# Kernel tuning notes

Measured on AMD Instinct MI355X. Metric: run time of the kernel, lower is better.

Reference implementation:

```python
"""Bidirectional hybrid encoder block: parallel gMLP-style chunked spatial-gating mixer and
differential-attention mixer, each widened with a SiLU gate path, merged by per-channel
sigmoid gates (Griffin-style), one output projection, sandwich RMSNorm.

Inputs:  x (BATCH, SEQ, D_MODEL) float32 plus per-layer parameters stacked over DEPTH.
Output:  (BATCH, SEQ, D_MODEL) float32.
"""
import math
import jax, jax.numpy as jnp
from jax import lax
import numpy as np

D_MODEL = 1024
BATCH = 32
SEQ = 2048
DEPTH = 1

GM_HEADS = 8
GM_HEAD_DIM = 128
GM_WIDTH = GM_HEADS * GM_HEAD_DIM
CHUNK = 128
DA_HEADS = 8
DA_QK_DIM = 64
DA_V_DIM = 2 * DA_QK_DIM
DA_WIDTH = DA_HEADS * DA_V_DIM
DA_QK_WIDTH = DA_HEADS * 2 * DA_QK_DIM
ROPE_THETA = 10000.0
Q_BLOCK = 128
EPS = 1e-6

SPLITS = [GM_WIDTH, GM_WIDTH, GM_WIDTH,
          DA_QK_WIDTH, DA_QK_WIDTH, DA_WIDTH, DA_WIDTH,
          D_MODEL, D_MODEL]
D_IN = sum(SPLITS)
SPLIT_POINTS = [int(s) for s in np.cumsum(SPLITS)[:-1]]


def rmsnorm(x, g):
    xf = x.astype(jnp.float32)
    out = xf * lax.rsqrt(jnp.mean(xf * xf, axis=-1, keepdims=True) + EPS)
    return (out * g.astype(jnp.float32)).astype(x.dtype)


def layernorm(x, g, b):
    xf = x.astype(jnp.float32)
    mu = jnp.mean(xf, axis=-1, keepdims=True)
    var = jnp.mean(jnp.square(xf - mu), axis=-1, keepdims=True)
    out = (xf - mu) * lax.rsqrt(var + EPS) * g.astype(jnp.float32) + b.astype(jnp.float32)
    return out.astype(x.dtype)


def rope(x, cos, sin):
    half = x.shape[-1] // 2
    x1, x2 = x[..., :half], x[..., half:]
    cos = cos.astype(x.dtype)
    sin = sin.astype(x.dtype)
    return jnp.concatenate([x1 * cos - x2 * sin, x2 * cos + x1 * sin], axis=-1)


def gmlp_branch(u, v, ln_g, ln_b, ws, bs):
    B, S, _ = v.shape
    nc = S // CHUNK
    vn = layernorm(v, ln_g, ln_b).reshape(B, nc, CHUNK, GM_HEADS, GM_HEAD_DIM)
    sv = jnp.einsum('hij,bcjhd->bcihd', ws.astype(v.dtype), vn)
    sv = sv + bs.T.astype(v.dtype)[None, None, :, :, None]
    return u * sv.reshape(B, S, GM_WIDTH)


def diff_attention(q, k, v, lq1, lk1, lq2, lk2, subln_g, lam_init, cos, sin):
    B, S, _ = q.shape
    q = q.reshape(B, S, DA_HEADS, 2, DA_QK_DIM)
    k = k.reshape(B, S, DA_HEADS, 2, DA_QK_DIM)
    v = v.reshape(B, S, DA_HEADS, DA_V_DIM)
    scale = DA_QK_DIM ** -0.5
    q1 = rope(q[..., 0, :], cos, sin) * scale
    q2 = rope(q[..., 1, :], cos, sin) * scale
    k1 = rope(k[..., 0, :], cos, sin)
    k2 = rope(k[..., 1, :], cos, sin)
    lam = (jnp.exp(jnp.sum(lq1.astype(jnp.float32) * lk1.astype(jnp.float32)))
           - jnp.exp(jnp.sum(lq2.astype(jnp.float32) * lk2.astype(jnp.float32)))
           + lam_init)
    nb = S // Q_BLOCK
    q1b = q1.reshape(B, nb, Q_BLOCK, DA_HEADS, DA_QK_DIM).transpose(1, 0, 2, 3, 4)
    q2b = q2.reshape(B, nb, Q_BLOCK, DA_HEADS, DA_QK_DIM).transpose(1, 0, 2, 3, 4)

    def block(args):
        a1, a2 = args
        p1 = jax.nn.softmax(jnp.einsum('bqhd,bkhd->bhqk', a1, k1).astype(jnp.float32), axis=-1)
        p2 = jax.nn.softmax(jnp.einsum('bqhd,bkhd->bhqk', a2, k2).astype(jnp.float32), axis=-1)
        attn = (p1 - lam * p2).astype(v.dtype)
        return jnp.einsum('bhqk,bkhe->bqhe', attn, v)

    o = lax.map(block, (q1b, q2b))
    o = o.transpose(1, 0, 2, 3, 4).reshape(B, S, DA_HEADS, DA_V_DIM)
    o = rmsnorm(o, subln_g) * jnp.asarray(1.0 - lam_init, dtype=o.dtype)
    return o.reshape(B, S, DA_WIDTH)


def setup_inputs(seed: int = 0) -> dict:
    key = jax.random.key(seed)
    ks = jax.random.split(key, 16)
    f32 = jnp.float32
    n = lambda k, shape: jax.random.normal(k, shape, dtype=f32)
    return {
        "x": n(ks[0], (BATCH, SEQ, D_MODEL)),
        "ln_pre_g": 1.0 + 0.05 * n(ks[1], (DEPTH, D_MODEL)),
        "w_in": n(ks[2], (DEPTH, D_MODEL, D_IN)) * D_MODEL ** -0.5,
        "gm_ln_g": 1.0 + 0.05 * n(ks[3], (DEPTH, GM_WIDTH)),
        "gm_ln_b": 0.05 * n(ks[4], (DEPTH, GM_WIDTH)),
        "gm_ws": n(ks[5], (DEPTH, GM_HEADS, CHUNK, CHUNK)) * CHUNK ** -0.5,
        "gm_bs": 1.0 + 0.1 * n(ks[6], (DEPTH, GM_HEADS, CHUNK)),
        "lambda_q1": 0.1 * n(ks[7], (DEPTH, DA_QK_DIM)),
        "lambda_k1": 0.1 * n(ks[8], (DEPTH, DA_QK_DIM)),
        "lambda_q2": 0.1 * n(ks[9], (DEPTH, DA_QK_DIM)),
        "lambda_k2": 0.1 * n(ks[10], (DEPTH, DA_QK_DIM)),
        "da_subln_g": 1.0 + 0.05 * n(ks[11], (DEPTH, DA_V_DIM)),
        "w_branch_a": n(ks[12], (DEPTH, GM_WIDTH, D_MODEL)) * GM_WIDTH ** -0.5,
        "w_branch_b": n(ks[13], (DEPTH, DA_WIDTH, D_MODEL)) * DA_WIDTH ** -0.5,
        "w_out": n(ks[14], (DEPTH, D_MODEL, D_MODEL)) * D_MODEL ** -0.5,
        "ln_post_g": 1.0 + 0.05 * n(ks[15], (DEPTH, D_MODEL)),
    }


def reference(x, ln_pre_g, w_in, gm_ln_g, gm_ln_b, gm_ws, gm_bs, lambda_q1, lambda_k1,
              lambda_q2, lambda_k2, da_subln_g, w_branch_a, w_branch_b, w_out, ln_post_g):
    S = x.shape[1]
    pos = jnp.arange(S, dtype=jnp.float32)
    inv_freq = 1.0 / (ROPE_THETA ** (jnp.arange(0, DA_QK_DIM, 2, dtype=jnp.float32) / DA_QK_DIM))
    ang = pos[:, None] * inv_freq[None, :]
    cos = jnp.cos(ang)[:, None, :]
    sin = jnp.sin(ang)[:, None, :]
    for l in range(DEPTH):
        lam_init = 0.8 - 0.6 * math.exp(-0.3 * l)
        h = rmsnorm(x, ln_pre_g[l])
        proj = jnp.einsum('bsd,de->bse', h, w_in[l])
        u, v, za, q, k, vv, zb, ga, gb = jnp.split(proj, SPLIT_POINTS, axis=-1)
        ya = gmlp_branch(u, v, gm_ln_g[l], gm_ln_b[l], gm_ws[l], gm_bs[l]) * jax.nn.silu(za)
        yb = diff_attention(q, k, vv, lambda_q1[l], lambda_k1[l], lambda_q2[l], lambda_k2[l],
                            da_subln_g[l], lam_init, cos, sin) * jax.nn.silu(zb)
        merged = (jax.nn.sigmoid(ga) * jnp.einsum('bse,ed->bsd', ya, w_branch_a[l])
                  + jax.nn.sigmoid(gb) * jnp.einsum('bse,ed->bsd', yb, w_branch_b[l]))
        out = jnp.einsum('bsd,de->bse', merged, w_out[l])
        x = x + rmsnorm(out, ln_post_g[l])
    return x
```

## Files before the change

kernel.hip:

```cpp
#include <hip/hip_runtime.h>
#include <hip/hip_cooperative_groups.h>
#include <cstdio>
#include <cstdint>
namespace cg = cooperative_groups;
namespace pg8 {
#define PG8_LAS __attribute__((address_space(3)))
typedef unsigned short bf16_t;
typedef short bf16x8 __attribute__((ext_vector_type(8)));
typedef float f32x4 __attribute__((ext_vector_type(4)));
typedef unsigned u32x4 __attribute__((ext_vector_type(4)));
constexpr int BM = 256, BK = 64, HALF = 128, HTB = HALF * BK * 2  , STAGE_BYTES = 8 * HTB, NXCD = 8, WGM = 8;

__host__ __device__ __forceinline__ int lds_byte(int r, int c) { const int st = (r >> 4) * 2 + (c >> 5), rr = r & 15, cc = c & 31, ob = rr * 64 + cc * 2; return st * 1024 + (ob ^ (((ob >> 9) & 1) << 5)); }
__host__ __device__ __forceinline__ void stage_rc(int b, int& R, int& C) { const int st = b / 1024, sb = b % 1024, swz = sb ^ (((sb >> 9) & 1) << 5); R = (st >> 1) * 16 + swz / 64; C = (st & 1) * 32 + (swz % 64) / 2; }
__host__ __device__ __forceinline__ int perm32(int rho) { const int n = rho >> 4, i = rho & 15; return 8 * (i >> 2) + 4 * n + (i & 3); }

struct Unit { int pm, pn; };
struct Gemm { const bf16_t* A; const bf16_t* Bt; int M, N, K; };

struct StaticOrder {
    int nM, nN, nwg, G, c;
    __host__ __device__ void init(int M, int N, int G_, int c_) { nM = M / BM; nN = N / BM; nwg = nM * nN; G = G_; c = c_; }
    __host__ __device__ bool next(int i, Unit& u) const {
        const long L = (long)i * G + c; if (L >= nwg) return false;
        int wgid = (int)L; { const int q = nwg / NXCD, r = nwg % NXCD, xcd = wgid % NXCD, off = wgid / NXCD; wgid = (xcd < r ? xcd * (q + 1) : r * (q + 1) + (xcd - r) * q) + off; }
        const int nig = WGM * nN, gid = wgid / nig, fm = gid * WGM, gsz = (nM - fm) < WGM ? (nM - fm) : WGM;
        u.pm = fm + ((wgid % nig) % gsz); u.pn = (wgid % nig) / gsz; return true;
    }
    __device__ __forceinline__ void a_ready(const Unit&) const {}
    __device__ __forceinline__ void done(const Unit&) const {}
};

template <class Epi, class Sched, bool ALIGN_EPI = false, bool SP2 = false>
__device__ __forceinline__ void gemm_phase(PG8_LAS unsigned char* lds, const Gemm g, const Sched& S, const Epi& E) {
    int tid_l = threadIdx.x; asm volatile("" : "+v"(tid_l));
    const int tid = tid_l, wid = __builtin_amdgcn_readfirstlane(tid >> 6), lane = tid & 63, wr = wid >> 2, wc = wid & 3, fr = lane & 15, fq = lane >> 4;
    const int K = g.K, nt = K / BK;
    unsigned voffA[2], voffB[2];
#pragma unroll
    for (int i = 0; i < 2; ++i) { int R, C; stage_rc(tid * 16 + i * 8192, R, C); const int Rb = Epi::PERM ? ((R & ~31) + perm32(R & 31)) : R;
        voffA[i] = (unsigned)(R * K + C) * 2u; voffB[i] = (unsigned)(Rb * K + C) * 2u; }
    const size_t kstep = (size_t)(BK * 2);
    const size_t hstep = (size_t)HALF * K * 2;
    const size_t tstep = 2 * hstep;
    const unsigned ldsw = (unsigned)wid * 1024u;
    const int aoff = lds_byte(wr * 64 + fr, fq * 8), boff = lds_byte(wc * 32 + fr, fq * 8);
#define PG8_SA(b, h) (((b) * 2 + (h)) * HTB)
#define PG8_SB(b, h) ((4 + (b) * 2 + (h)) * HTB)
#define PG8_STAGE(bufoff, gbase, voff) do { _Pragma("unroll") for (int _i = 0; _i < 2; ++_i) \
        __builtin_amdgcn_global_load_lds((const unsigned*)((const char*)(gbase) + (voff)[_i]), (PG8_LAS unsigned*)(lds + (bufoff) + ldsw + _i * 8192), 16, 0, 0); } while (0)
#define PG8_LDA(dst, b, h) do { _Pragma("unroll") for (int m = 0; m < 4; ++m) _Pragma("unroll") for (int k = 0; k < 2; ++k) dst[m][k] = *(const PG8_LAS bf16x8*)(lds + PG8_SA(b, h) + aoff + m * 2048 + k * 1024); } while (0)
#define PG8_LDB(dst, b, h) do { _Pragma("unroll") for (int n = 0; n < 2; ++n) _Pragma("unroll") for (int k = 0; k < 2; ++k) dst[n][k] = *(const PG8_LAS bf16x8*)(lds + PG8_SB(b, h) + boff + n * 2048 + k * 1024); } while (0)
#define PG8_MMA(ai, bj, At, Bt) do { __builtin_amdgcn_s_setprio(1); _Pragma("unroll") for (int m = 0; m < 4; ++m) _Pragma("unroll") for (int n = 0; n < 2; ++n) _Pragma("unroll") for (int k = 0; k < 2; ++k) \
        acc[ai][bj][m][n] = __builtin_amdgcn_mfma_f32_16x16x32_bf16(Bt[n][k], At[m][k], acc[ai][bj][m][n], 0, 0, 0); __builtin_amdgcn_s_setprio(0); } while (0)
#define PG8_WAIT_V(n) asm volatile("s_waitcnt vmcnt(" #n ")" ::: "memory")
#define PG8_WAIT_L(n) asm volatile("s_waitcnt lgkmcnt(" #n ")" ::: "memory")
#define PG8_BAR __builtin_amdgcn_s_barrier()
#define PG8_SCHED __builtin_amdgcn_sched_barrier(0)
    Unit cur, nxt; int ui = 0;
    if (!S.next(0, cur)) return;
    f32x4 acc[2][2][4][2];
#pragma unroll
    for (int a = 0; a < 2; ++a)
#pragma unroll
        for (int b = 0; b < 2; ++b)
#pragma unroll
            for (int m = 0; m < 4; ++m)
#pragma unroll
                for (int n = 0; n < 2; ++n) acc[a][b][m][n] = (f32x4){0.f, 0.f, 0.f, 0.f};
    bf16x8 At[4][2], B0[2][2], B1[2][2];
    const char* cA = (const char*)g.A + (size_t)cur.pm * tstep; const char* cB = (const char*)g.Bt + (size_t)cur.pn * tstep;
    S.a_ready(cur);
    if constexpr (SP2) {
        PG8_STAGE(PG8_SB(0, 0), cB, voffB); PG8_STAGE(PG8_SB(0, 1), cB + hstep, voffB); PG8_STAGE(PG8_SA(0, 0), cA, voffA); PG8_STAGE(PG8_SA(0, 1), cA + hstep, voffA);
        if (wr == 1) PG8_BAR;
        PG8_WAIT_V(2); PG8_BAR;
        PG8_STAGE(PG8_SB(1, 0), cB + kstep, voffB); PG8_STAGE(PG8_SA(1, 0), cA + kstep, voffA); PG8_STAGE(PG8_SB(1, 1), cB + hstep + kstep, voffB);
        PG8_WAIT_V(6); PG8_BAR;
    } else {
        PG8_STAGE(PG8_SB(0, 0), cB, voffB); PG8_STAGE(PG8_SA(0, 0), cA, voffA); PG8_STAGE(PG8_SB(0, 1), cB + hstep, voffB); PG8_STAGE(PG8_SA(0, 1), cA + hstep, voffA);
        if (wr == 1) PG8_BAR;
        PG8_WAIT_V(4); PG8_BAR;
        PG8_STAGE(PG8_SB(1, 0), cB + kstep, voffB); PG8_STAGE(PG8_SA(1, 0), cA + kstep, voffA); PG8_STAGE(PG8_SB(1, 1), cB + hstep + kstep, voffB);
        PG8_WAIT_V(6); PG8_BAR;
    }
    for (;;) {
        const bool has_next = S.next(ui + 1, nxt);
        const char* nA = has_next ? (const char*)g.A + (size_t)nxt.pm * tstep : cA; const char* nB = has_next ? (const char*)g.Bt + (size_t)nxt.pn * tstep : cB;
        for (int t = 0; t < nt; t += 2) {
            const bool last = (t == nt - 2);
            const char* a1 = cA + (size_t)(t + 1) * kstep;
            const char* a2 = last ? nA : cA + (size_t)(t + 2) * kstep; const char* b2 = last ? nB : cB + (size_t)(t + 2) * kstep;
            const char* a3 = a2 + kstep; const char* b3 = b2 + kstep;
            if (last && has_next) S.a_ready(nxt);
            if constexpr (SP2) {
            PG8_LDB(B0, 0, 0); PG8_LDB(B1, 0, 1); PG8_SCHED; PG8_LDA(At, 0, 0); PG8_STAGE(PG8_SA(1, 1), a1 + hstep, voffA);
            PG8_WAIT_V(8); PG8_WAIT_L(0); PG8_BAR; PG8_MMA(0, 0, At, B0); PG8_MMA(0, 1, At, B1); PG8_BAR; PG8_SCHED;
            PG8_LDA(At, 0, 1); PG8_STAGE(PG8_SB(0, 0), b2, voffB); PG8_STAGE(PG8_SB(0, 1), b2 + hstep, voffB); PG8_STAGE(PG8_SA(0, 0), a2, voffA);
            PG8_WAIT_V(8); PG8_WAIT_L(0); PG8_BAR; PG8_MMA(1, 0, At, B0); PG8_MMA(1, 1, At, B1); PG8_BAR; PG8_SCHED;
            PG8_LDB(B0, 1, 0); PG8_LDB(B1, 1, 1); PG8_SCHED; PG8_LDA(At, 1, 0); PG8_STAGE(PG8_SA(0, 1), a2 + hstep, voffA);
            PG8_WAIT_V(8); PG8_WAIT_L(0); PG8_BAR; PG8_MMA(0, 0, At, B0); PG8_MMA(0, 1, At, B1); PG8_BAR; PG8_SCHED;
            PG8_LDA(At, 1, 1); PG8_STAGE(PG8_SB(1, 0), b3, voffB); PG8_STAGE(PG8_SB(1, 1), b3 + hstep, voffB); PG8_STAGE(PG8_SA(1, 0), a3, voffA);
            PG8_WAIT_V(8); PG8_WAIT_L(0); PG8_BAR; PG8_MMA(1, 0, At, B0); PG8_MMA(1, 1, At, B1); PG8_BAR; PG8_SCHED;
            } else {
            PG8_LDB(B0, 0, 0); PG8_SCHED; PG8_LDA(At, 0, 0); PG8_STAGE(PG8_SA(1, 1), a1 + hstep, voffA);
            PG8_WAIT_L(8); PG8_BAR; PG8_WAIT_L(0); PG8_MMA(0, 0, At, B0); PG8_BAR; PG8_SCHED;
            PG8_LDB(B1, 0, 1); PG8_STAGE(PG8_SB(0, 0), b2, voffB);
            PG8_BAR; PG8_WAIT_L(0); PG8_MMA(0, 1, At, B1); PG8_BAR;
            PG8_LDA(At, 0, 1); PG8_STAGE(PG8_SA(0, 0), a2, voffA);
            PG8_BAR; PG8_WAIT_L(0); PG8_MMA(1, 0, At, B0); PG8_BAR; PG8_SCHED;
            PG8_STAGE(PG8_SB(0, 1), b2 + hstep, voffB);
            PG8_WAIT_V(6); PG8_BAR; PG8_MMA(1, 1, At, B1); PG8_BAR;
            PG8_LDB(B0, 1, 0); PG8_SCHED; PG8_LDA(At, 1, 0); PG8_STAGE(PG8_SA(0, 1), a2 + hstep, voffA);
            PG8_WAIT_L(8); PG8_BAR; PG8_WAIT_L(0); PG8_MMA(0, 0, At, B0); PG8_BAR; PG8_SCHED;
            PG8_LDB(B1, 1, 1); PG8_STAGE(PG8_SB(1, 0), b3, voffB);
            PG8_BAR; PG8_WAIT_L(0); PG8_MMA(0, 1, At, B1); PG8_BAR;
            PG8_LDA(At, 1, 1); PG8_STAGE(PG8_SA(1, 0), a3, voffA);
            PG8_BAR; PG8_WAIT_L(0); PG8_MMA(1, 0, At, B0); PG8_BAR; PG8_SCHED;
            PG8_STAGE(PG8_SB(1, 1), b3 + hstep, voffB);
            PG8_WAIT_V(6); PG8_BAR; PG8_MMA(1, 1, At, B1); PG8_BAR;
            }
        }
        if constexpr (ALIGN_EPI) { if (wr == 0) PG8_BAR; }
        if constexpr (!Epi::AFTER_DRAIN) { E(acc, cur, wr, wc, fr, fq); S.done(cur); }
        if (!has_next) break;
#pragma unroll
        for (int a = 0; a < 2; ++a)
#pragma unroll
            for (int b = 0; b < 2; ++b)
#pragma unroll
                for (int m = 0; m < 4; ++m)
#pragma unroll
                    for (int n = 0; n < 2; ++n) acc[a][b][m][n] = (f32x4){0.f, 0.f, 0.f, 0.f};
        cur = nxt; cA = nA; cB = nB; ++ui;
        if constexpr (ALIGN_EPI) { if (wr == 1) PG8_BAR; }
    }
    PG8_WAIT_V(0);
    if constexpr (!ALIGN_EPI) { if (wr == 0) PG8_BAR; }
    PG8_BAR;
    if constexpr (Epi::AFTER_DRAIN) { E.fused(acc, cur, wr, wc, fr, fq, lds, wid, lane); S.done(cur); }
#undef PG8_SA
#undef PG8_SB
#undef PG8_STAGE
#undef PG8_LDA
#undef PG8_LDB
#undef PG8_MMA
#undef PG8_WAIT_V
#undef PG8_WAIT_L
#undef PG8_BAR
#undef PG8_SCHED
}
}
#ifndef MK_N_LAUNCHES
#define MK_N_LAUNCHES 1
#endif
#define LAS __attribute__((address_space(3)))
using pg8::bf16_t; using pg8::bf16x8; using pg8::f32x4; using pg8::u32x4;
typedef float f32x16 __attribute__((ext_vector_type(16)));
typedef unsigned u32x2 __attribute__((ext_vector_type(2)));

constexpr int DMOD = 1024, SEQ = 2048, NB = 32, MTOT = NB * SEQ, BPG = 8, MG = BPG * SEQ, NGROUP = NB / BPG;
constexpr int NMAIN = 8192;
constexpr float EPS = 1e-6f;
constexpr float C2 = 0.125f * 1.4426950408889634f;
constexpr float LAM_INIT = 0.2f;
constexpr size_t MiB = 1u << 20;
constexpr size_t WS_WMAIN = 1 * MiB, WS_WVV = 17 * MiB, WS_WA = 19 * MiB, WS_WB = 21 * MiB, WS_WOUT = 23 * MiB, WS_GMWS = 25 * MiB,
                 WS_ROPE = 25 * MiB + 256 * 1024, WS_LNSUM = 26 * MiB, WS_ROWSS = 26 * MiB + 512 * 1024, WS_XN = 32 * MiB,
                 WS_PROJ = 160 * MiB, SEG_BYTES = 32 * MiB, WS_VT = 416 * MiB, WS_YA = 448 * MiB, WS_YB = 480 * MiB,
                 WS_TMP = 512 * MiB, WS_MERGED = 576 * MiB, WS_END = 608 * MiB;
constexpr size_t SEG_ELEMS = (size_t)MG * 1024;
enum { SEG_U = 0, SEG_V = 1, SEG_ZA = 2, SEG_Q = 3, SEG_K = 4, SEG_ZB = 5, SEG_GA = 6, SEG_GB = 7 };
constexpr int LDS_BYTES = 147456;

__device__ __forceinline__ unsigned pkbf(float lo, float hi) {
    typedef float f2 __attribute__((ext_vector_type(2))); typedef __bf16 b2 __attribute__((ext_vector_type(2)));
    f2 v = {lo, hi}; b2 b = __builtin_convertvector(v, b2); return __builtin_bit_cast(unsigned, b);
}
__device__ __forceinline__ float bflo(unsigned w) { return __uint_as_float(w << 16); }
__device__ __forceinline__ float bfhi(unsigned w) { return __uint_as_float(w & 0xffff0000u); }
__device__ __forceinline__ u32x4 pack8(f32x4 a, f32x4 b) { u32x4 w; w.x = pkbf(a[0], a[1]); w.y = pkbf(a[2], a[3]); w.z = pkbf(b[0], b[1]); w.w = pkbf(b[2], b[3]); return w; }
__device__ __forceinline__ float sigm(float x) { return __builtin_amdgcn_rcpf(1.f + __expf(-x)); }
__device__ __forceinline__ float wave_sum(float v) {
#pragma unroll
    for (int o = 1; o < 64; o <<= 1) v += __shfl_xor(v, o);
    return v;
}

struct EpiProj {
    static constexpr bool PERM = true, AFTER_DRAIN = false;
    bf16_t* base; const float* rope; float* lnsum;
    __device__ __forceinline__ void operator()(const f32x4 (&acc)[2][2][4][2], const pg8::Unit& u, int wr, int wc, int fr, int fq) const {
        const int seg = u.pn >> 2;
        bf16_t* O = base + (size_t)seg * SEG_ELEMS;
        const int col0 = (u.pn & 3) * 256 + wc * 32 + 8 * fq;
        const int row0 = u.pm * 256 + wr * 64 + fr;
        const int mode = (seg == SEG_ZA || seg == SEG_ZB) ? 1 : (seg >= SEG_GA ? 2 : ((seg == SEG_Q || seg == SEG_K) ? 3 : (seg == SEG_V ? 4 : 0)));
        const float qs = (seg == SEG_Q) ? C2 : 1.f;
#pragma unroll
        for (int ai = 0; ai < 2; ++ai)
#pragma unroll
            for (int m = 0; m < 4; ++m) {
                const int row = row0 + ai * 128 + m * 16;
                f32x4 cs0 = {1.f, 0.f, 1.f, 0.f}, cs1 = cs0;
                if (mode == 3) { const float* rp = rope + ((size_t)(row & (SEQ - 1)) * 32 + ((wc & 1) * 16 + 4 * fq)) * 2; cs0 = *(const f32x4*)rp; cs1 = *(const f32x4*)(rp + 4); }
                float s = 0.f, q = 0.f;
#pragma unroll
                for (int bj = 0; bj < 2; ++bj) {
                    f32x4 v0 = acc[ai][bj][m][0], v1 = acc[ai][bj][m][1];
                    if (mode == 1) {
#pragma unroll
                        for (int e = 0; e < 4; ++e) { v0[e] = v0[e] * sigm(v0[e]); v1[e] = v1[e] * sigm(v1[e]); }
                    } else if (mode == 2) {
#pragma unroll
                        for (int e = 0; e < 4; ++e) { v0[e] = sigm(v0[e]); v1[e] = sigm(v1[e]); }
                    } else if (mode == 3) {
                        f32x4 a, b;
                        a[0] = (v0[0] * cs0[0] - v0[1] * cs0[1]) * qs; a[1] = (v0[1] * cs0[0] + v0[0] * cs0[1]) * qs;
                        a[2] = (v0[2] * cs0[2] - v0[3] * cs0[3]) * qs; a[3] = (v0[3] * cs0[2] + v0[2] * cs0[3]) * qs;
                        b[0] = (v1[0] * cs1[0] - v1[1] * cs1[1]) * qs; b[1] = (v1[1] * cs1[0] + v1[0] * cs1[1]) * qs;
                        b[2] = (v1[2] * cs1[2] - v1[3] * cs1[3]) * qs; b[3] = (v1[3] * cs1[2] + v1[2] * cs1[3]) * qs;
                        v0 = a; v1 = b;
                    } else if (mode == 4) {
#pragma unroll
                        for (int e = 0; e < 4; ++e) { s += v0[e] + v1[e]; q += v0[e] * v0[e] + v1[e] * v1[e]; }
                    }
                    *(u32x4*)(O + (size_t)row * 1024 + col0 + bj * 128) = pack8(v0, v1);
                }
                if (mode == 4) {
                    s += __shfl_xor(s, 16); s += __shfl_xor(s, 32); q += __shfl_xor(q, 16); q += __shfl_xor(q, 32);
                    if (fq == 0) { unsafeAtomicAdd(lnsum + (size_t)row * 2, s); unsafeAtomicAdd(lnsum + (size_t)row * 2 + 1, q); }
                }
                asm volatile("" ::: "memory");
            }
    }
};
struct EpiPlain {
    static constexpr bool PERM = true, AFTER_DRAIN = false;
    bf16_t* O; int ldc;
    __device__ __forceinline__ void operator()(const f32x4 (&acc)[2][2][4][2], const pg8::Unit& u, int wr, int wc, int fr, int fq) const {
        const int col0 = u.pn * 256 + wc * 32 + 8 * fq, row0 = u.pm * 256 + wr * 64 + fr;
#pragma unroll
        for (int ai = 0; ai < 2; ++ai)
#pragma unroll
            for (int m = 0; m < 4; ++m)
#pragma unroll
                for (int bj = 0; bj < 2; ++bj)
                    *(u32x4*)(O + (size_t)(row0 + ai * 128 + m * 16) * ldc + col0 + bj * 128) = pack8(acc[ai][bj][m][0], acc[ai][bj][m][1]);
    }
};
struct EpiGateA {
    static constexpr bool PERM = true, AFTER_DRAIN = false;
    const bf16_t* G; float* T;
    __device__ __forceinline__ void operator()(const f32x4 (&acc)[2][2][4][2], const pg8::Unit& u, int wr, int wc, int fr, int fq) const {
        const int col0 = u.pn * 256 + wc * 32 + 8 * fq, row0 = u.pm * 256 + wr * 64 + fr;
#pragma unroll
        for (int ai = 0; ai < 2; ++ai)
#pragma unroll
            for (int m = 0; m < 4; ++m)
#pragma unroll
                for (int bj = 0; bj < 2; ++bj) {
                    const size_t off = (size_t)(row0 + ai * 128 + m * 16) * 1024 + col0 + bj * 128;
                    const u32x4 g = *(const u32x4*)(G + off);
                    f32x4 v0 = acc[ai][bj][m][0], v1 = acc[ai][bj][m][1];
                    v0[0] *= bflo(g.x); v0[1] *= bfhi(g.x); v0[2] *= bflo(g.y); v0[3] *= bfhi(g.y);
                    v1[0] *= bflo(g.z); v1[1] *= bfhi(g.z); v1[2] *= bflo(g.w); v1[3] *= bfhi(g.w);
                    *(f32x4*)(T + off) = v0; *(f32x4*)(T + off + 4) = v1;
                    asm volatile("" ::: "memory");
                }
    }
};
struct EpiGateB {
    static constexpr bool PERM = true, AFTER_DRAIN = false;
    const bf16_t* G; const float* T; bf16_t* O;
    __device__ __forceinline__ void operator()(const f32x4 (&acc)[2][2][4][2], const pg8::Unit& u, int wr, int wc, int fr, int fq) const {
        const int col0 = u.pn * 256 + wc * 32 + 8 * fq, row0 = u.pm * 256 + wr * 64 + fr;
#pragma unroll
        for (int ai = 0; ai < 2; ++ai)
#pragma unroll
            for (int m = 0; m < 4; ++m)
#pragma unroll
                for (int bj = 0; bj < 2; ++bj) {
                    const size_t off = (size_t)(row0 + ai * 128 + m * 16) * 1024 + col0 + bj * 128;
                    const u32x4 g = *(const u32x4*)(G + off);
                    f32x4 v0 = acc[ai][bj][m][0], v1 = acc[ai][bj][m][1];
                    const f32x4 t0 = *(const f32x4*)(T + off), t1 = *(const f32x4*)(T + off + 4);
                    v0[0] = t0[0] + v0[0] * bflo(g.x); v0[1] = t0[1] + v0[1] * bfhi(g.x); v0[2] = t0[2] + v0[2] * bflo(g.y); v0[3] = t0[3] + v0[3] * bfhi(g.y);
                    v1[0] = t1[0] + v1[0] * bflo(g.z); v1[1] = t1[1] + v1[1] * bfhi(g.z); v1[2] = t1[2] + v1[2] * bflo(g.w); v1[3] = t1[3] + v1[3] * bfhi(g.w);
                    *(u32x4*)(O + off) = pack8(v0, v1);
                    asm volatile("" ::: "memory");
                }
    }
};
struct EpiOut {
    static constexpr bool PERM = true, AFTER_DRAIN = false;
    float* O; float* rowss;
    __device__ __forceinline__ void operator()(const f32x4 (&acc)[2][2][4][2], const pg8::Unit& u, int wr, int wc, int fr, int fq) const {
        const int col0 = u.pn * 256 + wc * 32 + 8 * fq, row0 = u.pm * 256 + wr * 64 + fr;
#pragma unroll
        for (int ai = 0; ai < 2; ++ai)
#pragma unroll
            for (int m = 0; m < 4; ++m) {
                const int row = row0 + ai * 128 + m * 16; float q = 0.f;
#pragma unroll
                for (int bj = 0; bj < 2; ++bj) {
                    const f32x4 v0 = acc[ai][bj][m][0], v1 = acc[ai][bj][m][1];
                    float* p = O + (size_t)row * 1024 + col0 + bj * 128;
                    *(f32x4*)p = v0; *(f32x4*)(p + 4) = v1;
#pragma unroll
                    for (int e = 0; e < 4; ++e) q += v0[e] * v0[e] + v1[e] * v1[e];
                }
                q += __shfl_xor(q, 16); q += __shfl_xor(q, 32);
                if (fq == 0) unsafeAtomicAdd(rowss + row, q);
            }
    }
};

namespace att {
constexpr int KROW = 272, VROW = 144, KBUF = 64 * KROW, VBUF = 128 * VROW, BUFB = KBUF + VBUF;
constexpr int OFF_Q = 2 * BUFB, QW = 32 * KROW, OFF_WSF = OFF_Q + 8 * QW;
static_assert(OFF_WSF + 8 * 256 <= LDS_BYTES, "attention LDS map");
constexpr float THR = 8.f;
__device__ __forceinline__ int crow(int r, int hi) { return (r & 3) + 8 * (r >> 2) + 4 * hi; }
#define MFMA32(a, b, c) __builtin_amdgcn_mfma_f32_32x32x16_bf16((a), (b), (c), 0, 0, 0)

__device__ __forceinline__ void attn_unit(LAS unsigned char* lds, const bf16_t* __restrict__ Q, const bf16_t* __restrict__ K, const bf16_t* __restrict__ Vt,
                                          const bf16_t* __restrict__ ZB, bf16_t* __restrict__ YB, const float* __restrict__ subg, float lam, int bl, int h, int qb) {
    int tid_l = threadIdx.x; asm volatile("" : "+v"(tid_l));
    const int tid = tid_l, lane = tid & 63, wid = __builtin_amdgcn_readfirstlane(tid >> 6), r32 = lane & 31, hi = lane >> 5;
    const size_t rowq0 = (size_t)bl * SEQ + qb * 256 + wid * 32;
    LAS unsigned char* qlds = lds + OFF_Q + wid * QW;
    LAS float* wsf = (LAS float*)(lds + OFF_WSF + wid * 256);
#pragma unroll
    for (int i = 0; i < 8; ++i) { const int p = lane + 64 * i, row = p >> 4, ch = p & 15;
        const u32x4 v = *(const u32x4*)(Q + (rowq0 + row) * 1024 + h * 128 + ch * 8); *(LAS u32x4*)(qlds + row * KROW + ch * 16) = v; }
    const bf16_t* Kg = K + ((size_t)bl * SEQ) * 1024 + h * 128;
    const bf16_t* Vg = Vt + (size_t)(h * 128) * MG + (size_t)bl * SEQ;
    const int kr0 = tid >> 4, kc = tid & 15, vr0 = tid >> 3, vc = tid & 7;
    u32x4 sk0, sk1, sv0, sv1;
#define ATT_LOADK(t) do { const bf16_t* kp = Kg + (size_t)((t) * 64 + kr0) * 1024 + kc * 8; sk0 = *(const u32x4*)kp; sk1 = *(const u32x4*)(kp + 32 * 1024); } while (0)
#define ATT_LOADV(t) do { const bf16_t* vp = Vg + (size_t)vr0 * MG + (t) * 64 + vc * 8; sv0 = *(const u32x4*)vp; sv1 = *(const u32x4*)(vp + (size_t)64 * MG); } while (0)
#define ATT_WRITEK(b) do { LAS unsigned char* kb_ = lds + (b) * BUFB; *(LAS u32x4*)(kb_ + kr0 * KROW + kc * 16) = sk0; *(LAS u32x4*)(kb_ + (kr0 + 32) * KROW + kc * 16) = sk1; } while (0)
#define ATT_WRITEV(b) do { LAS unsigned char* kb_ = lds + (b) * BUFB; *(LAS u32x4*)(kb_ + KBUF + vr0 * VROW + vc * 16) = sv0; *(LAS u32x4*)(kb_ + KBUF + (vr0 + 64) * VROW + vc * 16) = sv1; } while (0)
    ATT_LOADK(0); ATT_LOADV(0); ATT_WRITEK(0); ATT_WRITEV(0);
    __syncthreads();
    f32x16 o[2][4];
#pragma unroll
    for (int mp = 0; mp < 2; ++mp)
#pragma unroll
        for (int eb = 0; eb < 4; ++eb)
#pragma unroll
            for (int r = 0; r < 16; ++r) o[mp][eb][r] = 0.f;
    float mref[2] = {0.f, 0.f}, lsum[2] = {0.f, 0.f};
    const int pi = (r32 & ~12) | ((r32 & 4) << 1) | ((r32 & 8) >> 1);
    const int koff = pi * KROW + hi * 16, qoff = r32 * KROW + hi * 16, voff = r32 * VROW + hi * 16;
    constexpr int NT = SEQ / 64;
#pragma unroll 1
    for (int t = 0; t < NT; ++t) {
        const int cur = t & 1;
        if (t + 1 < NT) ATT_LOADK(t + 1);
        LAS unsigned char* kb = lds + cur * BUFB; LAS unsigned char* vb = kb + KBUF;
        bf16x8 P[2][4];
#pragma unroll
        for (int mp = 0; mp < 2; ++mp) {
            bf16x8 qf[4];
#pragma unroll
            for (int ks = 0; ks < 4; ++ks) qf[ks] = *(LAS bf16x8*)(qlds + qoff + mp * 128 + ks * 32);
#pragma unroll
            for (int blk = 0; blk < 2; ++blk) {
                f32x16 s;
#pragma unroll
                for (int r = 0; r < 16; ++r) s[r] = 0.f;
#pragma unroll
                for (int ks = 0; ks < 4; ++ks) { const bf16x8 kf = *(LAS bf16x8*)(kb + blk * 32 * KROW + koff + mp * 128 + ks * 32); s = MFMA32(kf, qf[ks], s); }
                float rm = fmaxf(s[0], s[1]);
#pragma unroll
                for (int r = 2; r < 16; ++r) rm = fmaxf(rm, s[r]);
                rm = fmaxf(rm, __shfl_xor(rm, 32));
                const bool first = (t == 0 && blk == 0);
                if (first || __any(rm > mref[mp] + THR)) {
                    const float mnew = first ? rm : fmaxf(mref[mp], rm);
                    if (!first) {
                        const float alpha = __builtin_amdgcn_exp2f(mref[mp] - mnew);
                        lsum[mp] *= alpha;
                        if (hi == 0) wsf[r32] = alpha;
#pragma unroll
                        for (int r = 0; r < 16; ++r) { const float al = wsf[crow(r, hi)];
#pragma unroll
                            for (int eb = 0; eb < 4; ++eb) o[mp][eb][r] *= al; }
                        if (blk == 1) {
#pragma unroll
                            for (int j = 0; j < 2; ++j) { u32x4 w = __builtin_bit_cast(u32x4, P[mp][j]);
                                w.x = pkbf(bflo(w.x) * alpha, bfhi(w.x) * alpha); w.y = pkbf(bflo(w.y) * alpha, bfhi(w.y) * alpha);
                                w.z = pkbf(bflo(w.z) * alpha, bfhi(w.z) * alpha); w.w = pkbf(bflo(w.w) * alpha, bfhi(w.w) * alpha); P[mp][j] = __builtin_bit_cast(bf16x8, w); }
                        }
                    }
                    mref[mp] = mnew;
                }
                const float mm = mref[mp]; float ps = 0.f;
#pragma unroll
                for (int r = 0; r < 16; ++r) { const float p = __builtin_amdgcn_exp2f(s[r] - mm); s[r] = p; ps += p; }
                lsum[mp] += ps;
#pragma unroll
                for (int j = 0; j < 2; ++j) { u32x4 w; w.x = pkbf(s[8 * j], s[8 * j + 1]); w.y = pkbf(s[8 * j + 2], s[8 * j + 3]);
                    w.z = pkbf(s[8 * j + 4], s[8 * j + 5]); w.w = pkbf(s[8 * j + 6], s[8 * j + 7]); P[mp][2 * blk + j] = __builtin_bit_cast(bf16x8, w); }
            }
            __builtin_amdgcn_sched_barrier(0);
        }
        if (t + 1 < NT) { ATT_WRITEK(cur ^ 1); ATT_LOADV(t + 1); }
        __builtin_amdgcn_sched_barrier(0);
#pragma unroll
        for (int bj = 0; bj < 4; ++bj)
#pragma unroll
            for (int eb = 0; eb < 4; ++eb) { const bf16x8 vf = *(LAS bf16x8*)(vb + eb * 32 * VROW + voff + bj * 32);
                o[0][eb] = MFMA32(P[0][bj], vf, o[0][eb]); o[1][eb] = MFMA32(P[1][bj], vf, o[1][eb]); }
        if (t + 1 < NT) ATT_WRITEV(cur ^ 1);
        __syncthreads();
    }
#undef ATT_LOADK
#undef ATT_LOADV
#undef ATT_WRITEK
#undef ATT_WRITEV
    const float l0 = lsum[0] + __shfl_xor(lsum[0], 32), l1 = lsum[1] + __shfl_xor(lsum[1], 32);
    if (hi == 0) { wsf[r32] = 1.f / l0; wsf[32 + r32] = lam / l1; }
    float ss[16];
#pragma unroll
    for (int r = 0; r < 16; ++r) { const float a = wsf[crow(r, hi)], b = wsf[32 + crow(r, hi)]; float q = 0.f;
#pragma unroll
        for (int eb = 0; eb < 4; ++eb) { const float v = o[0][eb][r] * a - o[1][eb][r] * b; o[0][eb][r] = v; q += v * v; }
        ss[r] = q; }
#pragma unroll
    for (int r = 0; r < 16; ++r) {
#pragma unroll
        for (int sft = 1; sft < 32; sft <<= 1) ss[r] += __shfl_xor(ss[r], sft);
        ss[r] = __builtin_amdgcn_rsqf(ss[r] * (1.f / 128.f) + EPS) * (1.f - LAM_INIT);
    }
    float gsub[4];
#pragma unroll
    for (int eb = 0; eb < 4; ++eb) gsub[eb] = subg[eb * 32 + r32];
#pragma unroll
    for (int r = 0; r < 16; ++r) { const size_t off = (rowq0 + crow(r, hi)) * 1024 + h * 128 + r32;
#pragma unroll
        for (int eb = 0; eb < 4; ++eb) { const float z = __uint_as_float((unsigned)ZB[off + eb * 32] << 16);
            const float y = o[0][eb][r] * ss[r] * gsub[eb] * z; YB[off + eb * 32] = (bf16_t)(pkbf(y, 0.f) & 0xffffu); } }
}
}

namespace gm {
constexpr int TROW = 272;
__device__ __forceinline__ void unit(LAS unsigned char* lds, const bf16_t* __restrict__ V, const bf16_t* __restrict__ U, const bf16_t* __restrict__ SZA, bf16_t* __restrict__ YA,
                                     const float* __restrict__ lnsum, const float* __restrict__ lng, const float* __restrict__ lnb, const bf16_t* __restrict__ wsbf,
                                     const float* __restrict__ bs, int c, int h) {
    int tid_l = threadIdx.x; asm volatile("" : "+v"(tid_l));
    const int tid = tid_l, lane = tid & 63, wid = __builtin_amdgcn_readfirstlane(tid >> 6), r32 = lane & 31, hi = lane >> 5;
    const size_t row0 = (size_t)c * 128;
    {
        const int tok = tid & 127;
        const float sm = lnsum[(row0 + tok) * 2], sq = lnsum[(row0 + tok) * 2 + 1];
        const float mean = sm * (1.f / 1024.f), var = sq * (1.f / 1024.f) - mean * mean, rstd = __builtin_amdgcn_rsqf(fmaxf(var, 0.f) + EPS);
#pragma unroll
        for (int i = 0; i < 4; ++i) { const int dch = (tid >> 7) + 4 * i;
            const u32x4 raw = *(const u32x4*)(V + (row0 + tok) * 1024 + h * 128 + dch * 8);
            const unsigned w[4] = {raw.x, raw.y, raw.z, raw.w};
#pragma unroll
            for (int k = 0; k < 8; ++k) { const int d = dch * 8 + k; const float val = (k & 1) ? bfhi(w[k >> 1]) : bflo(w[k >> 1]);
                const float vn = (val - mean) * rstd * lng[h * 128 + d] + lnb[h * 128 + d];
                *(LAS bf16_t*)(lds + d * TROW + tok * 2) = (bf16_t)(pkbf(vn, 0.f) & 0xffffu); } }
    }
    __syncthreads();
    const int db = wid >> 1, ib0 = 2 * (wid & 1);
    f32x16 acc[2];
#pragma unroll
    for (int ii = 0; ii < 2; ++ii)
#pragma unroll
        for (int r = 0; r < 16; ++r) acc[ii][r] = 0.f;
#pragma unroll
    for (int ks = 0; ks < 8; ++ks) { const bf16x8 a = *(LAS bf16x8*)(lds + (32 * db + r32) * TROW + (16 * ks + 8 * hi) * 2);
#pragma unroll
        for (int ii = 0; ii < 2; ++ii) { const bf16x8 b = *(const bf16x8*)(wsbf + ((size_t)(h * 128 + 32 * (ib0 + ii) + r32) * 128 + 16 * ks + 8 * hi)); acc[ii] = MFMA32(a, b, acc[ii]); } }
#pragma unroll
    for (int ii = 0; ii < 2; ++ii) { const int i = 32 * (ib0 + ii) + r32; const float bsv = bs[h * 128 + i];
#pragma unroll
        for (int g4 = 0; g4 < 4; ++g4) { const size_t off = (row0 + i) * 1024 + h * 128 + 32 * db + 8 * g4 + 4 * hi;
            const u32x2 uu = *(const u32x2*)(U + off), zz = *(const u32x2*)(SZA + off);
            const float y0 = bflo(uu.x) * (acc[ii][4 * g4] + bsv) * bflo(zz.x), y1 = bfhi(uu.x) * (acc[ii][4 * g4 + 1] + bsv) * bfhi(zz.x);
            const float y2 = bflo(uu.y) * (acc[ii][4 * g4 + 2] + bsv) * bflo(zz.y), y3 = bfhi(uu.y) * (acc[ii][4 * g4 + 3] + bsv) * bfhi(zz.y);
            u32x2 w; w.x = pkbf(y0, y1); w.y = pkbf(y2, y3); *(u32x2*)(YA + off) = w; } }
    __syncthreads();
}
}

__device__ __forceinline__ int main_src_col(int n) {
    const int seg8 = n >> 10; int c = n & 1023; const int sseg = seg8 < 5 ? seg8 : seg8 + 1;
    if (seg8 == SEG_Q || seg8 == SEG_K) { const int p = c & 63; c = (c & ~63) | ((p >> 1) + 32 * (p & 1)); }
    return sseg * 1024 + c;
}
__device__ __forceinline__ void transpose_item(const float* __restrict__ W, int ldw, int mode, int coff, const float* __restrict__ gk, bf16_t* __restrict__ WT, int K, int nblk,
                                               LAS float* scr, int item, int lane) {
    const int kb = item / nblk, nb = item % nblk, k0 = 64 * kb, n0 = 32 * nb;
    const int nn = n0 + (lane & 31), srcc = mode ? main_src_col(nn) : coff + nn;
#pragma unroll 8
    for (int i = 0; i < 32; ++i) { const int kk = 2 * i + (lane >> 5); float w = W[(size_t)(k0 + kk) * ldw + srcc]; if (gk) w *= gk[k0 + kk]; scr[kk * 33 + (lane & 31)] = w; }
    asm volatile("s_waitcnt lgkmcnt(0)" ::: "memory");
    const int c = lane & 7;
#pragma unroll
    for (int j = 0; j < 4; ++j) { const int n = (lane >> 3) + 8 * j; const LAS float* s = scr + (8 * c) * 33 + n;
        u32x4 o; o.x = pkbf(s[0 * 33], s[1 * 33]); o.y = pkbf(s[2 * 33], s[3 * 33]); o.z = pkbf(s[4 * 33], s[5 * 33]); o.w = pkbf(s[6 * 33], s[7 * 33]);
        *(u32x4*)(WT + (size_t)(n0 + n) * K + k0 + 8 * c) = o; }
    asm volatile("s_waitcnt lgkmcnt(0)" ::: "memory");
}

struct Args { const float* in[16]; float* out; unsigned char* ws; int ph_lo, ph_hi; };
enum { IN_X = 0, IN_LNPRE, IN_WIN, IN_GMLNG, IN_GMLNB, IN_GMWS, IN_GMBS, IN_LQ1, IN_LK1, IN_LQ2, IN_LK2, IN_SUBG, IN_WA, IN_WB, IN_WOUT, IN_LNPOST };
constexpr int N_PHASES = 2 + 4 * NGROUP;

__global__ void __launch_bounds__(512, 2) fwd_kernel(Args a) {
    extern __shared__ __attribute__((aligned(16))) unsigned char lds_raw[];
    LAS unsigned char* lds = (LAS unsigned char*)lds_raw;
    const int tid = threadIdx.x, lane = tid & 63, wid = __builtin_amdgcn_readfirstlane(tid >> 6);
    const int G = gridDim.x, bx = blockIdx.x;
    const int vcu = (G % 8 == 0) ? (bx % 8) * (G / 8) + bx / 8 : bx;
    unsigned char* ws = a.ws;
    bf16_t* Wmain = (bf16_t*)(ws + WS_WMAIN); bf16_t* Wvv = (bf16_t*)(ws + WS_WVV); bf16_t* Wa = (bf16_t*)(ws + WS_WA); bf16_t* Wb = (bf16_t*)(ws + WS_WB); bf16_t* Wout = (bf16_t*)(ws + WS_WOUT);
    bf16_t* gmws = (bf16_t*)(ws + WS_GMWS); float* rope = (float*)(ws + WS_ROPE); float* lnsum = (float*)(ws + WS_LNSUM); float* rowss = (float*)(ws + WS_ROWSS);
    bf16_t* XN = (bf16_t*)(ws + WS_XN); bf16_t* PROJ = (bf16_t*)(ws + WS_PROJ); bf16_t* VT = (bf16_t*)(ws + WS_VT); bf16_t* YA = (bf16_t*)(ws + WS_YA); bf16_t* YB = (bf16_t*)(ws + WS_YB);
    float* TMP = (float*)(ws + WS_TMP); bf16_t* MERGED = (bf16_t*)(ws + WS_MERGED);
    const int lo = a.ph_lo, hi_ph = a.ph_hi;
#define IN(k) (lo <= (k) && (k) < hi_ph)
#define SYNC(k) do { if (MK_N_LAUNCHES == 1) { if ((k) + 1 < hi_ph) cg::this_grid().sync(); } } while (0)
    const int gw = vcu * 8 + wid, NGW = G * 8;

    if (IN(0)) {
        LAS float* scr = (LAS float*)(lds + wid * 16384);
        constexpr int I_MAIN = 16 * (NMAIN / 32), I_SQ = 16 * 32;
        for (int it = gw; it < I_MAIN + 4 * I_SQ; it += NGW) {
            int r = it;
            if (r < I_MAIN) { transpose_item(a.in[IN_WIN], 9216, 1, 0, a.in[IN_LNPRE], Wmain, 1024, NMAIN / 32, scr, r, lane); continue; } r -= I_MAIN;
            if (r < I_SQ) { transpose_item(a.in[IN_WIN], 9216, 0, 5120, a.in[IN_LNPRE], Wvv, 1024, 32, scr, r, lane); continue; } r -= I_SQ;
            if (r < I_SQ) { transpose_item(a.in[IN_WA], 1024, 0, 0, nullptr, Wa, 1024, 32, scr, r, lane); continue; } r -= I_SQ;
            if (r < I_SQ) { transpose_item(a.in[IN_WB], 1024, 0, 0, nullptr, Wb, 1024, 32, scr, r, lane); continue; } r -= I_SQ;
            transpose_item(a.in[IN_WOUT], 1024, 0, 0, nullptr, Wout, 1024, 32, scr, r, lane);
        }
        const float* x = a.in[IN_X];
        for (int m = gw; m < MTOT; m += NGW) {
            const f32x4* xr = (const f32x4*)(x + (size_t)m * 1024) + lane; f32x4 v[4]; float s = 0.f;
#pragma unroll
            for (int j = 0; j < 4; ++j) { v[j] = xr[64 * j]; s += (v[j][0] * v[j][0] + v[j][1] * v[j][1]) + (v[j][2] * v[j][2] + v[j][3] * v[j][3]); }
            const float rstd = 1.f / sqrtf(wave_sum(s) * (1.f / 1024.f) + EPS);
            u32x2* o8 = (u32x2*)(XN + (size_t)m * 1024) + lane;
#pragma unroll
            for (int j = 0; j < 4; ++j) { u32x2 w; w.x = pkbf(v[j][0] * rstd, v[j][1] * rstd); w.y = pkbf(v[j][2] * rstd, v[j][3] * rstd); o8[64 * j] = w; }
        }
        const int gt = vcu * 512 + tid, NGT = G * 512;
        for (int i = gt; i < SEQ * 32; i += NGT) { const int pos = i >> 5, fi = i & 31;
            const double inv = exp(-(double)fi * (9.210340371976184 / 32.0)); const double ang = (double)pos * inv;
            rope[2 * i] = (float)cos(ang); rope[2 * i + 1] = (float)sin(ang); }
        for (int i = gt; i < MTOT * 2; i += NGT) lnsum[i] = 0.f;
        for (int i = gt; i < MTOT; i += NGT) rowss[i] = 0.f;
        const float* gws = a.in[IN_GMWS];
        for (int i = gt; i < 8 * 128 * 128 / 2; i += NGT) ((unsigned*)gmws)[i] = pkbf(gws[2 * i], gws[2 * i + 1]);
        SYNC(0);
    }

#pragma unroll 1
    for (int g = 0; g < NGROUP; ++g) {
        const bf16_t* XNg = XN + (size_t)g * MG * 1024;
        if (IN(1 + 4 * g)) {
            { pg8::Gemm gm_{XNg, Wmain, MG, NMAIN, 1024}; pg8::StaticOrder S; S.init(MG, NMAIN, G, bx);
              EpiProj E{PROJ, rope, lnsum + (size_t)g * MG * 2};
              pg8::gemm_phase<EpiProj, pg8::StaticOrder, true, true>(lds, gm_, S, E); }
            { pg8::Gemm gm_{Wvv, XNg, 1024, MG, 1024}; pg8::StaticOrder S; S.init(1024, MG, G, bx);
              EpiPlain E{VT, MG};
              pg8::gemm_phase<EpiPlain, pg8::StaticOrder, false, true>(lds, gm_, S, E); }
            SYNC(1 + 4 * g);
        }
        if (IN(2 + 4 * g)) {
            int ln = threadIdx.x & 63; asm volatile("" : "+v"(ln));
            const float t1 = wave_sum(a.in[IN_LQ1][ln] * a.in[IN_LK1][ln]), t2 = wave_sum(a.in[IN_LQ2][ln] * a.in[IN_LK2][ln]);
            const float lam = __expf(t1) - __expf(t2) + LAM_INIT;
            for (int ui = vcu; ui < BPG * 8 * 8; ui += G) { const int bh = ui >> 3, qb = ui & 7;
                att::attn_unit(lds, PROJ + SEG_Q * SEG_ELEMS, PROJ + SEG_K * SEG_ELEMS, VT, PROJ + SEG_ZB * SEG_ELEMS, YB, a.in[IN_SUBG], lam, bh >> 3, bh & 7, qb); }
            __syncthreads();
            for (int ui = vcu; ui < (MG / 128) * 8; ui += G) { const int c = ui >> 3, h = ui & 7;
                gm::unit(lds, PROJ + SEG_V * SEG_ELEMS, PROJ + SEG_U * SEG_ELEMS, PROJ + SEG_ZA * SEG_ELEMS, YA, lnsum + (size_t)g * MG * 2, a.in[IN_GMLNG], a.in[IN_GMLNB], gmws, a.in[IN_GMBS], c, h); }
            SYNC(2 + 4 * g);
        }
        if (IN(3 + 4 * g)) {
            { pg8::Gemm gm_{YA, Wa, MG, 1024, 1024}; pg8::StaticOrder S; S.init(MG, 1024, G, bx);
              EpiGateA E{PROJ + SEG_GA * SEG_ELEMS, TMP};
              pg8::gemm_phase<EpiGateA, pg8::StaticOrder, false, true>(lds, gm_, S, E); }
            { pg8::Gemm gm_{YB, Wb, MG, 1024, 1024}; pg8::StaticOrder S; S.init(MG, 1024, G, bx);
              EpiGateB E{PROJ + SEG_GB * SEG_ELEMS, TMP, MERGED};
              pg8::gemm_phase<EpiGateB, pg8::StaticOrder, false, true>(lds, gm_, S, E); }
            SYNC(3 + 4 * g);
        }
        if (IN(4 + 4 * g)) {
            pg8::Gemm gm_{MERGED, Wout, MG, 1024, 1024}; pg8::StaticOrder S; S.init(MG, 1024, G, bx);
            EpiOut E{a.out + (size_t)g * MG * 1024, rowss + (size_t)g * MG};
            pg8::gemm_phase<EpiOut, pg8::StaticOrder, false, true>(lds, gm_, S, E);
            if (g == NGROUP - 1) SYNC(4 + 4 * g);
        }
    }
    if (IN(N_PHASES - 1)) {
        const float* x = a.in[IN_X]; const float* gp = a.in[IN_LNPOST];
        f32x4 gv[4];
#pragma unroll
        for (int j = 0; j < 4; ++j) gv[j] = ((const f32x4*)gp)[64 * j + lane];
        for (int m = gw; m < MTOT; m += NGW) {
            const float rs = 1.f / sqrtf(rowss[m] * (1.f / 1024.f) + EPS);
            const f32x4* xr = (const f32x4*)(x + (size_t)m * 1024) + lane; f32x4* orow = (f32x4*)(a.out + (size_t)m * 1024) + lane;
#pragma unroll
            for (int j = 0; j < 4; ++j) { const f32x4 ov = orow[64 * j]; orow[64 * j] = xr[64 * j] + ov * rs * gv[j]; }
        }
    }
#undef IN
#undef SYNC
}

extern "C" void kernel_launch(void* const* d_in, const int* in_sizes, int n_in, void* d_out, int out_size, void* d_ws, size_t ws_size, hipStream_t stream) {
    static int grid = 0;
    if (grid == 0) {
        if (n_in != 16 || in_sizes[0] != MTOT * DMOD || out_size != MTOT * DMOD || ws_size < WS_END) { fprintf(stderr, "kernel_launch: unexpected shapes / workspace (n_in %d, ws %zu)\n", n_in, ws_size); grid = -1; return; }
        int dev = 0, cus = 0, per_cu = 0;
        hipGetDevice(&dev); hipDeviceGetAttribute(&cus, hipDeviceAttributeMultiprocessorCount, dev);
        if (hipFuncSetAttribute((const void*)fwd_kernel, hipFuncAttributeMaxDynamicSharedMemorySize, LDS_BYTES) != hipSuccess) { fprintf(stderr, "kernel_launch: hipFuncSetAttribute failed\n"); grid = -1; return; }
        if (hipOccupancyMaxActiveBlocksPerMultiprocessor(&per_cu, (const void*)fwd_kernel, 512, LDS_BYTES) != hipSuccess || per_cu < 1) { fprintf(stderr, "kernel_launch: occupancy query gave %d\n", per_cu); per_cu = 1; }
        (void)hipGetLastError();
        grid = cus * per_cu;
    }
    if (grid < 0) return;
    Args a{};
    for (int i = 0; i < 16; ++i) a.in[i] = (const float*)d_in[i];
    a.out = (float*)d_out; a.ws = (unsigned char*)d_ws;
#if MK_N_LAUNCHES == 1
    a.ph_lo = 0; a.ph_hi = N_PHASES;
    void* args[] = {&a};
    hipError_t e = hipLaunchCooperativeKernel((const void*)fwd_kernel, dim3(grid), dim3(512), args, LDS_BYTES, stream);
    if (e != hipSuccess) fprintf(stderr, "kernel_launch: cooperative launch failed: %s (grid %d)\n", hipGetErrorString(e), grid);
#else
    for (int p = 0; p < N_PHASES; ++p) { a.ph_lo = p; a.ph_hi = p + 1; hipLaunchKernelGGL(fwd_kernel, dim3(grid), dim3(512), LDS_BYTES, stream, a); }
#endif
}
```

Baseline: 3.825 ms.

## Replace cooperative grid sync with hierarchical per-XCD atomic barrier

Replaces cg::this_grid().sync() between phases with a custom two-level barrier. Blocks first arrive on a per-XCD counter, then one leader per XCD arrives on a top-level counter, and the rest spin on generation words with s_sleep. The goal is less barrier latency and less cross-die atomic traffic in the persistent kernel. The risks are subtle memory-ordering or counting bugs. Membership counts are discovered at runtime, and a spin timeout escape hatch could let blocks proceed early.

New measurement: 3.547 ms. -7.3%, faster.

```diff
diff --git a/kernel.hip b/kernel.hip
--- a/kernel.hip
+++ b/kernel.hip
@@ -510,6 +510,74 @@
     asm volatile("s_waitcnt lgkmcnt(0)" ::: "memory");
 }
 
+#define XB_TMO      128
+#define XB_XCNT(j)  (256  + 64 * (j))
+#define XB_XSUB(j)  (1280 + 64 * (j))
+#define XB_XGEN(j)  (2304 + 64 * (j))
+#define XB_TOP      3328
+#define XB_TOPGEN   3392
+#define XCD_BAR_WORDS 3456
+#define XB_SPIN_CAP (1u << 18)
+
+__device__ __forceinline__ unsigned xb_ld(unsigned* p)              { return __hip_atomic_load(p, __ATOMIC_RELAXED, __HIP_MEMORY_SCOPE_AGENT); }
+__device__ __forceinline__ unsigned xb_add(unsigned* p, unsigned v) { return __hip_atomic_fetch_add(p, v, __ATOMIC_RELAXED, __HIP_MEMORY_SCOPE_AGENT); }
+__device__ __forceinline__ unsigned xb_xcc_id() { return (unsigned)__builtin_amdgcn_s_getreg((3 << 11) | 20) & 0xFu; }
+#define XB_SPIN(cond, bar) do { unsigned _sp = 0; while (cond) { __builtin_amdgcn_s_sleep(1); \
+    if ((++_sp & 255u) == 0u) { if (xb_ld(&(bar)[XB_TMO])) break; if (_sp > XB_SPIN_CAP) { atomicAdd(&(bar)[XB_TMO], 1u); break; } } } } while (0)
+
+struct XcdBarrier {
+    unsigned* bar; unsigned x;
+    volatile LAS unsigned* st;
+};
+
+__device__ __forceinline__ XcdBarrier xcd_barrier_post(unsigned* bar, volatile LAS unsigned* st) {
+    XcdBarrier b; b.bar = bar; b.x = xb_xcc_id(); b.st = st;
+    if (threadIdx.x == 0) (void)xb_add(&bar[XB_XCNT(b.x)], 1u);
+    return b;
+}
+__device__ __forceinline__ void xcd_barrier_complete(unsigned* bar, unsigned x, unsigned& nloc, unsigned& nx) {
+    const unsigned G = gridDim.x * gridDim.y * gridDim.z;
+    unsigned sum, cnt, mine, sp = 0u;
+    for (;;) {
+        sum = 0u; cnt = 0u; mine = 0u;
+#pragma unroll
+        for (unsigned j = 0; j < 16; ++j) { const unsigned c = xb_ld(&bar[XB_XCNT(j)]); sum += c; cnt += (c > 0u) ? 1u : 0u; mine = (j == x) ? c : mine; }
+        if (sum == G) break;
+        __builtin_amdgcn_s_sleep(1);
+        if ((++sp & 255u) == 0u) { if (xb_ld(&bar[XB_TMO])) break; if (sp > XB_SPIN_CAP) { atomicAdd(&bar[XB_TMO], 1u); break; } }
+    }
+    nloc = mine > 0u ? mine : 1u; nx = cnt > 0u ? cnt : 1u;
+}
+
+__device__ __forceinline__ void xcd_barrier(const XcdBarrier& b) {
+    asm volatile("s_waitcnt vmcnt(0)" ::: "memory");
+    __syncthreads();
+    if (threadIdx.x == 0) {
+        unsigned* bar = b.bar;
+        __builtin_amdgcn_s_waitcnt(0);
+        unsigned nloc = b.st[0], nx = b.st[1];
+        if (nloc == 0u) { xcd_barrier_complete(bar, b.x, nloc, nx); b.st[0] = nloc; b.st[1] = nx; }
+        const unsigned old = xb_add(&bar[XB_XSUB(b.x)], 1u);
+        const unsigned gen = old / nloc;
+        if (old + 1u == (gen + 1u) * nloc) {
+            __builtin_amdgcn_fence(__ATOMIC_RELEASE, "agent");
+            asm volatile("s_waitcnt vmcnt(0)" ::: "memory");
+            const unsigned og = xb_add(&bar[XB_TOP], 1u);
+            const unsigned tg = og / nx;
+            if (og + 1u == (tg + 1u) * nx) xb_add(&bar[XB_TOPGEN], 1u);
+            else XB_SPIN(xb_ld(&bar[XB_TOPGEN]) == tg, bar);
+            __builtin_amdgcn_fence(__ATOMIC_ACQUIRE, "agent");
+            xb_add(&bar[XB_XGEN(b.x)], 1u);
+            asm volatile("s_waitcnt vmcnt(0)" ::: "memory");
+        } else {
+            XB_SPIN(xb_ld(&bar[XB_XGEN(b.x)]) == gen, bar);
+            __builtin_amdgcn_fence(__ATOMIC_ACQUIRE, "agent");
+            asm volatile("s_waitcnt vmcnt(0)" ::: "memory");
+        }
+    }
+    __syncthreads();
+}
+
 struct Args { const float* in[16]; float* out; unsigned char* ws; int ph_lo, ph_hi; };
 enum { IN_X = 0, IN_LNPRE, IN_WIN, IN_GMLNG, IN_GMLNB, IN_GMWS, IN_GMBS, IN_LQ1, IN_LK1, IN_LQ2, IN_LK2, IN_SUBG, IN_WA, IN_WB, IN_WOUT, IN_LNPOST };
 constexpr int N_PHASES = 2 + 4 * NGROUP;
@@ -526,11 +594,17 @@
     bf16_t* XN = (bf16_t*)(ws + WS_XN); bf16_t* PROJ = (bf16_t*)(ws + WS_PROJ); bf16_t* VT = (bf16_t*)(ws + WS_VT); bf16_t* YA = (bf16_t*)(ws + WS_YA); bf16_t* YB = (bf16_t*)(ws + WS_YB);
     float* TMP = (float*)(ws + WS_TMP); bf16_t* MERGED = (bf16_t*)(ws + WS_MERGED);
     const int lo = a.ph_lo, hi_ph = a.ph_hi;
+    volatile LAS unsigned* bst = (volatile LAS unsigned*)(lds + LDS_BYTES - 64);
+    if (tid == 0) { bst[0] = 0u; bst[1] = 0u; }
+    __syncthreads();
+    unsigned* barw = (unsigned*)ws + 4096;
+    XcdBarrier xbar; xbar.bar = barw; xbar.x = 0; xbar.st = bst;
 #define IN(k) (lo <= (k) && (k) < hi_ph)
-#define SYNC(k) do { if (MK_N_LAUNCHES == 1) { if ((k) + 1 < hi_ph) cg::this_grid().sync(); } } while (0)
+#define SYNC(k) do { if (MK_N_LAUNCHES == 1) { if ((k) + 1 < hi_ph) xcd_barrier(xbar); } } while (0)
     const int gw = vcu * 8 + wid, NGW = G * 8;
 
     if (IN(0)) {
+        if (bx == 0) for (int i = tid; i < XCD_BAR_WORDS; i += 512) barw[i] = 0u;
         LAS float* scr = (LAS float*)(lds + wid * 16384);
         constexpr int I_MAIN = 16 * (NMAIN / 32), I_SQ = 16 * 32;
         for (int it = gw; it < I_MAIN + 4 * I_SQ; it += NGW) {
@@ -559,7 +633,7 @@
         for (int i = gt; i < MTOT; i += NGT) rowss[i] = 0.f;
         const float* gws = a.in[IN_GMWS];
         for (int i = gt; i < 8 * 128 * 128 / 2; i += NGT) ((unsigned*)gmws)[i] = pkbf(gws[2 * i], gws[2 * i + 1]);
-        SYNC(0);
+        if (MK_N_LAUNCHES == 1) { cg::this_grid().sync(); xbar = xcd_barrier_post(barw, bst); }
     }
 
 #pragma unroll 1
```
